# Kernel tuning notes

Hardware: AMD Instinct MI355X
Metric: run time of the kernel (lower is better)

## Reference

```python
"""Hybrid bidirectional encoder block: parallel differential-attention and multi-head-latent-attention branches with per-channel sigmoid-gated merge, followed by a dense SwiGLU FFN.

Inputs:  x_prompt (BATCH, SEQ, D_MODEL), x_sample (DEC_BATCH, DEC_SEQ, D_MODEL), plus weights stacked on a leading DEPTH axis.
Outputs: (y_prompt (BATCH, SEQ, D_MODEL), y_sample (DEC_BATCH, DEC_SEQ, D_MODEL)), both computed with the same parameter arrays.
"""
import math
import jax, jax.numpy as jnp
from jax import lax
import numpy as np

D_MODEL = 2048
BATCH = 1
SEQ = 8192
DEPTH = 1
DEC_BATCH = 1
DEC_SEQ = 16384

DA_HEADS = 8
DA_QK_DIM = 64
DA_V_DIM = 2 * DA_QK_DIM
DA_ROT_DIM = DA_QK_DIM // 4
MLA_HEADS = 8
MLA_Q_RANK = 512
MLA_KV_RANK = 512
MLA_NOPE_DIM = 128
MLA_ROPE_DIM = 64
MLA_V_DIM = 128
ROPE_THETA = 500000.0
Q_BLOCK = 128
NORM_EPS = 1e-6
FFN_HIDDEN = -(-8 * D_MODEL // (3 * 256)) * 256
DA_Q_COLS = DA_HEADS * 2 * DA_QK_DIM
DA_K_COLS = DA_HEADS * 2 * DA_QK_DIM
DA_V_COLS = DA_HEADS * DA_V_DIM
GATE_COLS = 2 * D_MODEL
IN_COLS = DA_Q_COLS + DA_K_COLS + DA_V_COLS + MLA_Q_RANK + MLA_KV_RANK + MLA_ROPE_DIM + GATE_COLS
DA_OUT = DA_HEADS * DA_V_DIM
MLA_OUT = MLA_HEADS * MLA_V_DIM


def rmsnorm(x, g):
    xf = x.astype(jnp.float32)
    y = xf * lax.rsqrt(jnp.mean(xf * xf, axis=-1, keepdims=True) + NORM_EPS)
    return (y * g.astype(jnp.float32)).astype(x.dtype)


def rope(x, rot_dim):
    """Rotary (rotate-half) on the first rot_dim dims of the last axis; x is (B, S, ..., d)."""
    s = x.shape[1]
    pos = jnp.arange(s, dtype=jnp.float32)
    inv_freq = ROPE_THETA ** (-jnp.arange(0, rot_dim, 2, dtype=jnp.float32) / rot_dim)
    ang = pos[:, None] * inv_freq[None, :]
    ang = ang.reshape((s,) + (1,) * (x.ndim - 3) + (rot_dim // 2,))
    cos, sin = jnp.cos(ang), jnp.sin(ang)
    xr = x[..., :rot_dim].astype(jnp.float32)
    x1, x2 = xr[..., : rot_dim // 2], xr[..., rot_dim // 2:]
    rot = jnp.concatenate([x1 * cos - x2 * sin, x2 * cos + x1 * sin], axis=-1).astype(x.dtype)
    return jnp.concatenate([rot, x[..., rot_dim:]], axis=-1)


def to_blocks(t):
    """(B, S, ...) -> (S // Q_BLOCK, B, Q_BLOCK, ...)."""
    b, s = t.shape[:2]
    return jnp.moveaxis(t.reshape((b, s // Q_BLOCK, Q_BLOCK) + t.shape[2:]), 1, 0)


def from_blocks(t):
    """(nb, B, Q_BLOCK, ...) -> (B, S, ...)."""
    t = jnp.moveaxis(t, 0, 1)
    return t.reshape((t.shape[0], t.shape[1] * t.shape[2]) + t.shape[3:])


def softmax_f32(s, scale):
    return jax.nn.softmax(s.astype(jnp.float32) * scale, axis=-1)


def diff_attention(q, k, v, lam, subln_g, lambda_init):
    """q, k: (B, S, H, 2, DA_QK_DIM); v: (B, S, H, DA_V_DIM) -> (B, S, H*DA_V_DIM)."""
    b, s = q.shape[:2]
    scale = DA_QK_DIM ** -0.5
    k1, k2 = k[..., 0, :], k[..., 1, :]

    def block(qb):
        a1 = softmax_f32(jnp.einsum('bqhd,bkhd->bhqk', qb[..., 0, :], k1), scale)
        a2 = softmax_f32(jnp.einsum('bqhd,bkhd->bhqk', qb[..., 1, :], k2), scale)
        a = (a1 - lam * a2).astype(v.dtype)
        return jnp.einsum('bhqk,bkhd->bqhd', a, v)

    o = from_blocks(lax.map(block, to_blocks(q)))
    o = rmsnorm(o, subln_g) * (1.0 - lambda_init)
    return o.reshape(b, s, DA_OUT)


def mla_attention(c_q, c_kv, k_rope, q_norm_g, w_q_b, kv_norm_g, w_kv_b):
    """Latent attention: c_q (B,S,Q_RANK), c_kv (B,S,KV_RANK), k_rope (B,S,ROPE_DIM) -> (B,S,H*V)."""
    b, s = c_q.shape[:2]
    q = (rmsnorm(c_q, q_norm_g) @ w_q_b).reshape(b, s, MLA_HEADS, MLA_NOPE_DIM + MLA_ROPE_DIM)
    q_nope, q_rope = q[..., :MLA_NOPE_DIM], rope(q[..., MLA_NOPE_DIM:], MLA_ROPE_DIM)
    kv = (rmsnorm(c_kv, kv_norm_g) @ w_kv_b).reshape(b, s, MLA_HEADS, MLA_NOPE_DIM + MLA_V_DIM)
    k_nope, v = kv[..., :MLA_NOPE_DIM], kv[..., MLA_NOPE_DIM:]
    k_r = rope(k_rope[:, :, None, :], MLA_ROPE_DIM)[:, :, 0, :]
    scale = (MLA_NOPE_DIM + MLA_ROPE_DIM) ** -0.5

    def block(qs):
        qn, qr = qs
        sc = jnp.einsum('bqhd,bkhd->bhqk', qn, k_nope) + jnp.einsum('bqhd,bkd->bhqk', qr, k_r)
        p = softmax_f32(sc, scale).astype(v.dtype)
        return jnp.einsum('bhqk,bkhd->bqhd', p, v)

    o = from_blocks(lax.map(block, (to_blocks(q_nope), to_blocks(q_rope))))
    return o.reshape(b, s, MLA_OUT)


def encoder_layer(x, lambda_init, attn_norm_g, w_in, da_lambda_q1, da_lambda_k1, da_lambda_q2,
                  da_lambda_k2, da_subln_g, mla_q_norm_g, mla_w_q_b, mla_kv_norm_g, mla_w_kv_b,
                  w_branch_da, w_branch_mla, w_out, ffn_norm_g, w_gate, w_up, w_down):
    b, s, _ = x.shape
    h = rmsnorm(x, attn_norm_g)
    proj = h @ w_in
    cuts = np.cumsum([DA_Q_COLS, DA_K_COLS, DA_V_COLS, MLA_Q_RANK, MLA_KV_RANK, MLA_ROPE_DIM]).tolist()
    q_da, k_da, v_da, c_q, c_kv, k_rope, gate_logits = jnp.split(proj, cuts, axis=-1)
    q_da = rope(q_da.reshape(b, s, DA_HEADS, 2, DA_QK_DIM), DA_ROT_DIM)
    k_da = rope(k_da.reshape(b, s, DA_HEADS, 2, DA_QK_DIM), DA_ROT_DIM)
    v_da = v_da.reshape(b, s, DA_HEADS, DA_V_DIM)
    lam = (jnp.exp(jnp.sum(da_lambda_q1.astype(jnp.float32) * da_lambda_k1.astype(jnp.float32)))
           - jnp.exp(jnp.sum(da_lambda_q2.astype(jnp.float32) * da_lambda_k2.astype(jnp.float32)))
           + lambda_init)
    o_da = diff_attention(q_da, k_da, v_da, lam, da_subln_g, lambda_init)
    o_mla = mla_attention(c_q, c_kv, k_rope, mla_q_norm_g, mla_w_q_b, mla_kv_norm_g, mla_w_kv_b)
    gates = jax.nn.sigmoid(gate_logits.astype(jnp.float32)).astype(x.dtype)
    g_da, g_mla = gates[..., :D_MODEL], gates[..., D_MODEL:]
    merged = g_da * (o_da @ w_branch_da) + g_mla * (o_mla @ w_branch_mla)
    x = x + merged @ w_out
    h = rmsnorm(x, ffn_norm_g)
    x = x + (jax.nn.silu(h @ w_gate) * (h @ w_up)) @ w_down
    return x


def trunk(x, attn_norm_g, w_in, da_lambda_q1, da_lambda_k1, da_lambda_q2, da_lambda_k2, da_subln_g,
          mla_q_norm_g, mla_w_q_b, mla_kv_norm_g, mla_w_kv_b, w_branch_da, w_branch_mla, w_out,
          ffn_norm_g, w_gate, w_up, w_down, final_norm_g):
    for l in range(DEPTH):
        lambda_init = 0.8 - 0.6 * math.exp(-0.3 * l)
        x = encoder_layer(x, lambda_init, attn_norm_g[l], w_in[l], da_lambda_q1[l], da_lambda_k1[l],
                          da_lambda_q2[l], da_lambda_k2[l], da_subln_g[l], mla_q_norm_g[l], mla_w_q_b[l],
                          mla_kv_norm_g[l], mla_w_kv_b[l], w_branch_da[l], w_branch_mla[l], w_out[l],
                          ffn_norm_g[l], w_gate[l], w_up[l], w_down[l])
    return rmsnorm(x, final_norm_g)


def setup_inputs(seed: int = 0) -> dict:
    key = jax.random.key(seed)
    ks = jax.random.split(key, 24)

    def w(k, shape, fan_in):
        return jax.random.normal(k, shape, jnp.float32) * fan_in ** -0.5

    def gain(k, shape):
        return 1.0 + 0.02 * jax.random.normal(k, shape, jnp.float32)

    def lam(k):
        return 0.1 * jax.random.normal(k, (DEPTH, DA_QK_DIM), jnp.float32)

    return {
        "x_prompt": jax.random.normal(ks[0], (BATCH, SEQ, D_MODEL), jnp.float32),
        "x_sample": jax.random.normal(ks[1], (DEC_BATCH, DEC_SEQ, D_MODEL), jnp.float32),
        "attn_norm_g": gain(ks[2], (DEPTH, D_MODEL)),
        "w_in": w(ks[3], (DEPTH, D_MODEL, IN_COLS), D_MODEL),
        "da_lambda_q1": lam(ks[4]),
        "da_lambda_k1": lam(ks[5]),
        "da_lambda_q2": lam(ks[6]),
        "da_lambda_k2": lam(ks[7]),
        "da_subln_g": gain(ks[8], (DEPTH, DA_V_DIM)),
        "mla_q_norm_g": gain(ks[9], (DEPTH, MLA_Q_RANK)),
        "mla_w_q_b": w(ks[10], (DEPTH, MLA_Q_RANK, MLA_HEADS * (MLA_NOPE_DIM + MLA_ROPE_DIM)), MLA_Q_RANK),
        "mla_kv_norm_g": gain(ks[11], (DEPTH, MLA_KV_RANK)),
        "mla_w_kv_b": w(ks[12], (DEPTH, MLA_KV_RANK, MLA_HEADS * (MLA_NOPE_DIM + MLA_V_DIM)), MLA_KV_RANK),
        "w_branch_da": w(ks[13], (DEPTH, DA_OUT, D_MODEL), DA_OUT),
        "w_branch_mla": w(ks[14], (DEPTH, MLA_OUT, D_MODEL), MLA_OUT),
        "w_out": w(ks[15], (DEPTH, D_MODEL, D_MODEL), D_MODEL),
        "ffn_norm_g": gain(ks[16], (DEPTH, D_MODEL)),
        "w_gate": w(ks[17], (DEPTH, D_MODEL, FFN_HIDDEN), D_MODEL),
        "w_up": w(ks[18], (DEPTH, D_MODEL, FFN_HIDDEN), D_MODEL),
        "w_down": w(ks[19], (DEPTH, FFN_HIDDEN, D_MODEL), FFN_HIDDEN),
        "final_norm_g": gain(ks[20], (D_MODEL,)),
    }


def reference(x_prompt, x_sample, attn_norm_g, w_in, da_lambda_q1, da_lambda_k1, da_lambda_q2,
              da_lambda_k2, da_subln_g, mla_q_norm_g, mla_w_q_b, mla_kv_norm_g, mla_w_kv_b,
              w_branch_da, w_branch_mla, w_out, ffn_norm_g, w_gate, w_up, w_down, final_norm_g):
    params = (attn_norm_g, w_in, da_lambda_q1, da_lambda_k1, da_lambda_q2, da_lambda_k2, da_subln_g,
              mla_q_norm_g, mla_w_q_b, mla_kv_norm_g, mla_w_kv_b, w_branch_da, w_branch_mla, w_out,
              ffn_norm_g, w_gate, w_up, w_down, final_norm_g)
    y_prompt = trunk(x_prompt, *params)
    y_sample = trunk(x_sample, *params)
    return (y_prompt, y_sample)
```

## Files before the change

kernel.hip:

```cpp
#include <hip/hip_runtime.h>
#include <hip/hip_cooperative_groups.h>
#include <cstdio>
#include <cstdint>
namespace cg = cooperative_groups;

#define LAS __attribute__((address_space(3)))
typedef unsigned short bf16_t;
typedef short bf16x8 __attribute__((ext_vector_type(8)));
typedef short s16x4 __attribute__((ext_vector_type(4)));
typedef float f32x4 __attribute__((ext_vector_type(4)));
typedef float f32x16 __attribute__((ext_vector_type(16)));
typedef unsigned u32x4 __attribute__((ext_vector_type(4)));
typedef unsigned u32x2 __attribute__((ext_vector_type(2)));

constexpr int DM = 2048, S0 = 8192, S1 = 16384, T = S0 + S1;
constexpr int FF = 5632;
constexpr float EPS = 1e-6f;
constexpr float LOG2E = 1.4426950408889634f;

constexpr size_t MiB = 1u << 20;
constexpr size_t WS_SSQ = 0;
constexpr size_t WS_BAR = 2 * MiB;
constexpr size_t WS_RSTD = 2 * MiB + 256 * 1024;
constexpr size_t WS_TDA = 3 * MiB;
// ... 137 lines not shown
#pragma unroll
    for (int a = 0; a < 2; ++a)
#pragma unroll
        for (int b = 0; b < 2; ++b)
#pragma unroll
            for (int m = 0; m < 4; ++m)
#pragma unroll
                for (int n = 0; n < 2; ++n) acc[a][b][m][n] = (f32x4){0.f, 0.f, 0.f, 0.f};
    bf16x8 At[4][2], B0[2][2], B1[2][2];
    const char* cA = (const char*)g.A + (size_t)cur.pm * tstepA; const char* cB = (const char*)g.Bt + (size_t)cur.pn * tstepB;
    PG8_STAGE(PG8_SB(0, 0), cB, voffB); PG8_STAGE(PG8_SB(0, 1), cB + hstepB, voffB); PG8_STAGE(PG8_SA(0, 0), cA, voffA); PG8_STAGE(PG8_SA(0, 1), cA + hstepA, voffA);
    if (wr == 1) PG8_BAR;
    PG8_WAIT_V(2); PG8_BAR;
    PG8_STAGE(PG8_SB(1, 0), cB + kstep, voffB); PG8_STAGE(PG8_SA(1, 0), cA + kstep, voffA); PG8_STAGE(PG8_SB(1, 1), cB + hstepB + kstep, voffB);
    PG8_WAIT_V(6); PG8_BAR;
    for (;;) {
        const bool has_next = S.next(ui + 1, nxt);
        const char* nA = has_next ? (const char*)g.A + (size_t)nxt.pm * tstepA : cA; const char* nB = has_next ? (const char*)g.Bt + (size_t)nxt.pn * tstepB : cB;
        for (int t = 0; t < nt; t += 2) {
            const bool last = (t == nt - 2);
            const char* a1 = cA + (size_t)(t + 1) * kstep;
            const char* a2 = last ? nA : cA + (size_t)(t + 2) * kstep; const char* b2 = last ? nB : cB + (size_t)(t + 2) * kstep;
            const char* a3 = a2 + kstep; const char* b3 = b2 + kstep;
            PG8_LDB(B0, 0, 0); PG8_LDB(B1, 0, 1); PG8_SCHED; PG8_LDA(At, 0, 0); PG8_STAGE(PG8_SA(1, 1), a1 + hstepA, voffA);
            PG8_WAIT_V(8); PG8_WAIT_L(0); PG8_BAR; PG8_MMA(0, 0, At, B0); PG8_MMA(0, 1, At, B1); PG8_BAR; PG8_SCHED;
            PG8_LDA(At, 0, 1); PG8_STAGE(PG8_SB(0, 0), b2, voffB); PG8_STAGE(PG8_SB(0, 1), b2 + hstepB, voffB); PG8_STAGE(PG8_SA(0, 0), a2, voffA);
            PG8_WAIT_V(8); PG8_WAIT_L(0); PG8_BAR; PG8_MMA(1, 0, At, B0); PG8_MMA(1, 1, At, B1); PG8_BAR; PG8_SCHED;
            PG8_LDB(B0, 1, 0); PG8_LDB(B1, 1, 1); PG8_SCHED; PG8_LDA(At, 1, 0); PG8_STAGE(PG8_SA(0, 1), a2 + hstepA, voffA);
            PG8_WAIT_V(8); PG8_WAIT_L(0); PG8_BAR; PG8_MMA(0, 0, At, B0); PG8_MMA(0, 1, At, B1); PG8_BAR; PG8_SCHED;
            PG8_LDA(At, 1, 1); PG8_STAGE(PG8_SB(1, 0), b3, voffB); PG8_STAGE(PG8_SB(1, 1), b3 + hstepB, voffB); PG8_STAGE(PG8_SA(1, 0), a3, voffA);
            PG8_WAIT_V(8); PG8_WAIT_L(0); PG8_BAR; PG8_MMA(1, 0, At, B0); PG8_MMA(1, 1, At, B1); PG8_BAR; PG8_SCHED;
        }
        if (wr == 0) PG8_BAR;
        E(acc, cur, wr, wc, fr, fq);
        if (!has_next) break;
#pragma unroll
        for (int a = 0; a < 2; ++a)
#pragma unroll
            for (int b = 0; b < 2; ++b)
#pragma unroll
                for (int m = 0; m < 4; ++m)
#pragma unroll
                    for (int n = 0; n < 2; ++n) acc[a][b][m][n] = (f32x4){0.f, 0.f, 0.f, 0.f};
        cur = nxt; cA = nA; cB = nB; ++ui;
        if (wr == 1) PG8_BAR;
    }
    PG8_WAIT_V(0);
    PG8_BAR;
#undef PG8_SA
#undef PG8_SB
#undef PG8_STAGE
#undef PG8_LDA
#undef PG8_LDB
#undef PG8_MMA
#undef PG8_WAIT_V
#undef PG8_WAIT_L
#undef PG8_BAR
#undef PG8_SCHED
}
}

typedef const f32x4 (&AccRef)[2][2][4][2];
__device__ __forceinline__ u32x4 pack8(f32x4 v0, f32x4 v1) { u32x4 w; w.x = cvt_pk_bf16(v0[0], v0[1]); w.y = cvt_pk_bf16(v0[2], v0[3]); w.z = cvt_pk_bf16(v1[0], v1[1]); w.w = cvt_pk_bf16(v1[2], v1[3]); return w; }
__device__ __forceinline__ float sumsq4(f32x4 v) { return (v[0] * v[0] + v[1] * v[1]) + (v[2] * v[2] + v[3] * v[3]); }

struct EpiIn {
    static constexpr bool PERM = true;
    bf16_t* QKV; bf16_t* CQKV; bf16_t* KR; float* ssq_q; float* ssq_kv; const float* tda; const float* tmla;
    __device__ __forceinline__ void operator()(AccRef acc, const pg8::Unit& u, int wr, int wc, int fr, int fq) const {
        const int pn = u.pn, row0 = u.pm * 256 + wr * 64 + fr, cl = wc * 32 + 8 * fq;
        if (pn < 12) {
            const bool rope = (pn < 8) && ((wc & 1) == 0) && (fq < 2);
#pragma unroll
            for (int ai = 0; ai < 2; ++ai)
#pragma unroll
                for (int m = 0; m < 4; ++m) {
                    const int row = row0 + ai * 128 + m * 16; const int pos = row < S0 ? row : row - S0;
                    f32x4 cs = (f32x4){1.f, 1.f, 1.f, 1.f}, sn = (f32x4){0.f, 0.f, 0.f, 0.f};
                    if (rope) { cs = *(const f32x4*)(tda + (size_t)pos * 16 + 4 * fq); sn = *(const f32x4*)(tda + (size_t)pos * 16 + 8 + 4 * fq); }
#pragma unroll
                    for (int bj = 0; bj < 2; ++bj) {
                        const f32x4 v0 = acc[ai][bj][m][0], v1 = acc[ai][bj][m][1];
                        const f32x4 o0 = v0 * cs - v1 * sn, o1 = v1 * cs + v0 * sn;
                        *(u32x4*)(QKV + (size_t)row * 3072 + pn * 256 + bj * 128 + cl) = rope ? pack8(o0, o1) : pack8(v0, v1);
                    }
                }
        } else if (pn < 16) {
            float* ssq = pn < 14 ? ssq_q : ssq_kv;
#pragma unroll
            for (int ai = 0; ai < 2; ++ai)
#pragma unroll
                for (int m = 0; m < 4; ++m) {
                    const int row = row0 + ai * 128 + m * 16; float s = 0.f;
#pragma unroll
                    for (int bj = 0; bj < 2; ++bj) {
                        const f32x4 v0 = acc[ai][bj][m][0], v1 = acc[ai][bj][m][1];
                        s += sumsq4(v0) + sumsq4(v1);
                        *(u32x4*)(CQKV + (size_t)row * 1024 + (pn - 12) * 256 + bj * 128 + cl) = pack8(v0, v1);
                    }
                    s += shx<16>(s); s = add_halves(s);
                    if (fq == 0) ssq[(size_t)row * 8 + (pn & 1) * 4 + wc] = s;
                }
        } else {
            if (wc < 2) {
                const int g4 = 4 * (4 * wc + fq);
#pragma unroll
                for (int ai = 0; ai < 2; ++ai)
#pragma unroll
                    for (int m = 0; m < 4; ++m) {
                        const int row = row0 + ai * 128 + m * 16; const int pos = row < S0 ? row : row - S0;
                        const f32x4 cs = *(const f32x4*)(tmla + (size_t)pos * 64 + g4), sn = *(const f32x4*)(tmla + (size_t)pos * 64 + 32 + g4);
                        const f32x4 v0 = acc[ai][0][m][0], v1 = acc[ai][0][m][1];
                        const f32x4 o0 = v0 * cs - v1 * sn, o1 = v1 * cs + v0 * sn;
                        *(u32x4*)(KR + (size_t)row * 64 + cl) = pack8(o0, o1);
                    }
            }
        }
    }
};
struct EpiQb {
    static constexpr bool PERM = true;
    bf16_t* QM; const float* ssq_q; const float* tmla;
    __device__ __forceinline__ void operator()(AccRef acc, const pg8::Unit& u, int wr, int wc, int fr, int fq) const {
        const int pn = u.pn, row0 = u.pm * 256 + wr * 64 + fr, cl = wc * 32 + 8 * fq;
        const int g4 = 4 * (4 * (wc & 1) + fq);
        const bool rp0 = ((pn * 4 + 0 + (wc >> 1)) % 3) == 2, rp1 = ((pn * 4 + 2 + (wc >> 1)) % 3) == 2;
#pragma unroll
        for (int ai = 0; ai < 2; ++ai)
#pragma unroll
            for (int m = 0; m < 4; ++m) {
                const int row = row0 + ai * 128 + m * 16; const int pos = row < S0 ? row : row - S0;
                const f32x4 sa = *(const f32x4*)(ssq_q + (size_t)row * 8), sb = *(const f32x4*)(ssq_q + (size_t)row * 8 + 4);
                const float rs = rsqrtf((((sa[0] + sa[1]) + (sa[2] + sa[3])) + ((sb[0] + sb[1]) + (sb[2] + sb[3]))) * (1.0f / 512.0f) + EPS);
                f32x4 cs = (f32x4){1.f, 1.f, 1.f, 1.f}, sn = (f32x4){0.f, 0.f, 0.f, 0.f};
                if (rp0 || rp1) { cs = *(const f32x4*)(tmla + (size_t)pos * 64 + g4); sn = *(const f32x4*)(tmla + (size_t)pos * 64 + 32 + g4); }
#pragma unroll
                for (int bj = 0; bj < 2; ++bj) {
                    const bool rp = bj ? rp1 : rp0;
                    const f32x4 v0 = acc[ai][bj][m][0] * rs, v1 = acc[ai][bj][m][1] * rs;
                    const f32x4 o0 = v0 * cs - v1 * sn, o1 = v1 * cs + v0 * sn;
                    *(u32x4*)(QM + (size_t)row * 1536 + pn * 256 + bj * 128 + cl) = rp ? pack8(o0, o1) : pack8(v0, v1);
                }
            }
    }
};
struct EpiScale {
    static constexpr bool PERM = true;
    bf16_t* O; int ldo; const float* ssq; float inv_n;
    __device__ __forceinline__ void operator()(AccRef acc, const pg8::Unit& u, int wr, int wc, int fr, int fq) const {
        const int pn = u.pn, row0 = u.pm * 256 + wr * 64 + fr, cl = wc * 32 + 8 * fq;
#pragma unroll
        for (int ai = 0; ai < 2; ++ai)
#pragma unroll
            for (int m = 0; m < 4; ++m) {
                const int row = row0 + ai * 128 + m * 16;
                const f32x4 sa = *(const f32x4*)(ssq + (size_t)row * 8), sb = *(const f32x4*)(ssq + (size_t)row * 8 + 4);
                const float rs = rsqrtf((((sa[0] + sa[1]) + (sa[2] + sa[3])) + ((sb[0] + sb[1]) + (sb[2] + sb[3]))) * inv_n + EPS);
#pragma unroll
                for (int bj = 0; bj < 2; ++bj)
                    *(u32x4*)(O + (size_t)row * ldo + pn * 256 + bj * 128 + cl) = pack8(acc[ai][bj][m][0] * rs, acc[ai][bj][m][1] * rs);
            }
    }
};
__device__ __forceinline__ void unpack8(u32x4 w, f32x4& a, f32x4& b) { a = (f32x4){bf_lo(w.x), bf_hi(w.x), bf_lo(w.y), bf_hi(w.y)}; b = (f32x4){bf_lo(w.z), bf_hi(w.z), bf_lo(w.w), bf_hi(w.w)}; }
struct EpiPlain {
    static constexpr bool PERM = true;
    bf16_t* O; int ldo;
    __device__ __forceinline__ void operator()(AccRef acc, const pg8::Unit& u, int wr, int wc, int fr, int fq) const {
        const int pn = u.pn, row0 = u.pm * 256 + wr * 64 + fr, cl = wc * 32 + 8 * fq;
#pragma unroll
        for (int ai = 0; ai < 2; ++ai)
#pragma unroll
            for (int m = 0; m < 4; ++m) {
                const int row = row0 + ai * 128 + m * 16;
#pragma unroll
                for (int bj = 0; bj < 2; ++bj) *(u32x4*)(O + (size_t)row * ldo + pn * 256 + bj * 128 + cl) = pack8(acc[ai][bj][m][0], acc[ai][bj][m][1]);
            }
    }
};
template <int MODE> struct EpiGate {
    static constexpr bool PERM = true;
    bf16_t* MRG; const bf16_t* TMP;
    __device__ __forceinline__ void operator()(AccRef acc, const pg8::Unit& u, int wr, int wc, int fr, int fq) const {
        const int pn = u.pn, row0 = u.pm * 256 + wr * 64 + fr, cl = wc * 32 + 8 * fq;
#pragma unroll
        for (int ai = 0; ai < 2; ++ai)
#pragma unroll
            for (int m = 0; m < 4; ++m) {
                const int row = row0 + ai * 128 + m * 16;
#pragma unroll
                for (int bj = 0; bj < 2; ++bj) {
                    const size_t off = (size_t)row * 2048 + pn * 256 + bj * 128 + cl;
                    f32x4 g0 = acc[ai][bj][m][0], g1 = acc[ai][bj][m][1];
#pragma unroll
                    for (int e = 0; e < 4; ++e) { g0[e] = sigmoidf_(g0[e]); g1[e] = sigmoidf_(g1[e]); }
                    f32x4 m0, m1; unpack8(*(const u32x4*)(MRG + off), m0, m1);
                    if (MODE == 0) { m0 = m0 * g0; m1 = m1 * g1; }
                    else { f32x4 t0, t1; unpack8(*(const u32x4*)(TMP + off), t0, t1); m0 = m0 + g0 * t0; m1 = m1 + g1 * t1; }
                    *(u32x4*)(MRG + off) = pack8(m0, m1);
                }
            }
    }
};
struct EpiX1 {
    static constexpr bool PERM = true;
    const float* x0; const float* x1; bf16_t* XB;
    __device__ __forceinline__ void operator()(AccRef acc, const pg8::Unit& u, int wr, int wc, int fr, int fq) const {
        const int pn = u.pn, row0 = u.pm * 256 + wr * 64 + fr, cl = wc * 32 + 8 * fq;
#pragma unroll
        for (int ai = 0; ai < 2; ++ai)
#pragma unroll
            for (int m = 0; m < 4; ++m) {
                const int row = row0 + ai * 128 + m * 16;
                const float* xr = row < S0 ? x0 + (size_t)row * DM : x1 + (size_t)(row - S0) * DM;
#pragma unroll
                for (int bj = 0; bj < 2; ++bj) {
                    const int col = pn * 256 + bj * 128 + cl;
                    const f32x4 a0 = *(const f32x4*)(xr + col) + acc[ai][bj][m][0], a1 = *(const f32x4*)(xr + col + 4) + acc[ai][bj][m][1];
                    *(u32x4*)(XB + (size_t)row * DM + col) = pack8(a0, a1);
                }
            }
    }
};
struct EpiX2 {
    static constexpr bool PERM = true;
    bf16_t* XB;
    __device__ __forceinline__ void operator()(AccRef acc, const pg8::Unit& u, int wr, int wc, int fr, int fq) const {
        const int pn = u.pn, row0 = u.pm * 256 + wr * 64 + fr, cl = wc * 32 + 8 * fq;
#pragma unroll
        for (int ai = 0; ai < 2; ++ai)
#pragma unroll
            for (int m = 0; m < 4; ++m) {
                const int row = row0 + ai * 128 + m * 16;
#pragma unroll
                for (int bj = 0; bj < 2; ++bj) {
                    const size_t off = (size_t)row * DM + pn * 256 + bj * 128 + cl;
                    f32x4 m0, m1; unpack8(*(const u32x4*)(XB + off), m0, m1);
                    *(u32x4*)(XB + off) = pack8(m0 + acc[ai][bj][m][0], m1 + acc[ai][bj][m][1]);
                }
            }
    }
};
struct EpiSwiGLU {
    static constexpr bool PERM = true;
    bf16_t* ACT; const float* rstd;
    __device__ __forceinline__ void operator()(AccRef acc, const pg8::Unit& u, int wr, int wc, int fr, int fq) const {
        const int pn = u.pn, row0 = u.pm * 256 + wr * 64 + fr, cl = wc * 32 + 8 * fq;
#pragma unroll
        for (int ai = 0; ai < 2; ++ai)
#pragma unroll
            for (int m = 0; m < 4; ++m) {
                const int row = row0 + ai * 128 + m * 16;
                const float rs = rstd[row];
                f32x4 a[2];
#pragma unroll
                for (int n = 0; n < 2; ++n) { const f32x4 gt = acc[ai][0][m][n] * rs, up = acc[ai][1][m][n] * rs;
#pragma unroll
                    for (int e = 0; e < 4; ++e) a[n][e] = gt[e] * sigmoidf_(gt[e]) * up[e]; }
                *(u32x4*)(ACT + (size_t)row * FF + pn * 128 + cl) = pack8(a[0], a[1]);
            }
    }
};

namespace att {
constexpr int KVBLK = 64, SHM_V = 16384, SHM_K = 16384, SHM_KR = 8192;
#define KSWZ(row, colB) ((row) * 256 + ((colB) ^ (((row) & 15) << 4)))
#define KRSWZ(row, colB) ((row) * 128 + ((colB) ^ ((((row) >> 1) & 7) << 4)))
#define SBAR() __builtin_amdgcn_sched_barrier(0)
__device__ __forceinline__ int crow(int r, int hi) { return (r & 3) + 8 * (r >> 2) + 4 * hi; }
template <int MODE> struct Cst { static constexpr float SCALE = MODE ? 0.07216878364870322f : 0.125f; static constexpr float C = SCALE * LOG2E; static constexpr float THRS = 8.0f / SCALE; };

template <int MODE> __device__ __forceinline__ void partialSM(f32x16& p0, f32x16& p1, float& m_reg, float& mn, float& alpha) {
    constexpr float C = Cst<MODE>::C;
    float pmax = p0[0];
#pragma unroll
    for (int r = 1; r < 16; ++r) pmax = fmaxf(pmax, p0[r]);
#pragma unroll
    for (int r = 0; r < 16; ++r) pmax = fmaxf(pmax, p1[r]);
    { auto rr = __builtin_amdgcn_permlane32_swap(__float_as_uint(pmax), __float_as_uint(pmax), false, false);
      pmax = fmaxf(__uint_as_float(rr[0]), __uint_as_float(rr[1])); }
    if (__builtin_expect(__all(pmax - m_reg <= Cst<MODE>::THRS), 1)) { mn = m_reg; alpha = 1.f; }
    else { mn = fmaxf(m_reg, pmax); alpha = __builtin_amdgcn_exp2f((m_reg - mn) * C); m_reg = mn; }
    const float mnC = -mn * C;
#pragma unroll
    for (int r = 0; r < 16; ++r) p0[r] = fmaf(p0[r], C, mnC);
#pragma unroll
    for (int r = 0; r < 16; ++r) p1[r] = fmaf(p1[r], C, mnC);
#pragma unroll
    for (int r = 0; r < 16; ++r) p0[r] = __builtin_amdgcn_exp2f(p0[r]);
}
__device__ __forceinline__ void finishSM(f32x16& p0, f32x16& p1, float alpha, float& l_reg, bf16x8& pa0, bf16x8& pa1, bf16x8& pa2, bf16x8& pa3) {
#pragma unroll
    for (int r = 0; r < 16; ++r) p1[r] = __builtin_amdgcn_exp2f(p1[r]);
    typedef float f32x2 __attribute__((ext_vector_type(2)));
    f32x2 s2 = (f32x2){p0[0], p0[1]};
#pragma unroll
    for (int r = 2; r < 16; r += 2) s2 += (f32x2){p0[r], p0[r + 1]};
#pragma unroll
    for (int r = 0; r < 16; r += 2) s2 += (f32x2){p1[r], p1[r + 1]};
    float ps = s2.x + s2.y;
    { auto rr = __builtin_amdgcn_permlane32_swap(__float_as_uint(ps), __float_as_uint(ps), false, false);
      ps = __uint_as_float(rr[0]) + __uint_as_float(rr[1]); }
    l_reg = l_reg * alpha + ps;
#define PK4(P, BASE, OUT) do { unsigned a0 = cvt_pk_bf16(P[BASE + 0], P[BASE + 1]), a1 = cvt_pk_bf16(P[BASE + 2], P[BASE + 3]);   \
    unsigned b0 = cvt_pk_bf16(P[BASE + 4], P[BASE + 5]), b1 = cvt_pk_bf16(P[BASE + 6], P[BASE + 7]);                              \
    auto r0 = __builtin_amdgcn_permlane32_swap(a0, b0, false, false); auto r1 = __builtin_amdgcn_permlane32_swap(a1, b1, false, false); \
    u32x4 w = {r0[0], r1[0], r0[1], r1[1]}; OUT = *reinterpret_cast<bf16x8*>(&w); } while (0)
    PK4(p0, 0, pa0); PK4(p0, 8, pa1); PK4(p1, 0, pa2); PK4(p1, 8, pa3);
#undef PK4
}
template <int MODE> __device__ __forceinline__ void qkt(f32x16& p0, f32x16& p1, const LAS unsigned char* Kt, const LAS unsigned char* Krt, const bf16x8* qr, int r32, int hi, int comp) {
    p0 = f32x16{}; p1 = f32x16{};
    constexpr int NDN = MODE ? 8 : 4;
#pragma unroll
    for (int d0 = 0; d0 < NDN; ++d0) { const int cb = ((MODE ? 0 : comp * 64) + d0 * 16 + hi * 8) * 2;
        const bf16x8 b0 = *(const LAS bf16x8*)(Kt + KSWZ(r32, cb));
        const bf16x8 b1 = *(const LAS bf16x8*)(Kt + KSWZ(32 + r32, cb));
        p0 = __builtin_amdgcn_mfma_f32_32x32x16_bf16(b0, qr[d0], p0, 0, 0, 0);
        p1 = __builtin_amdgcn_mfma_f32_32x32x16_bf16(b1, qr[d0], p1, 0, 0, 0); }
    if constexpr (MODE == 1) {
#pragma unroll
        for (int d0 = 0; d0 < 4; ++d0) { const int cb = (d0 * 16 + hi * 8) * 2;
            const bf16x8 b0 = *(const LAS bf16x8*)(Krt + KRSWZ(r32, cb));
            const bf16x8 b1 = *(const LAS bf16x8*)(Krt + KRSWZ(32 + r32, cb));
            p0 = __builtin_amdgcn_mfma_f32_32x32x16_bf16(b0, qr[8 + d0], p0, 0, 0, 0);
            p1 = __builtin_amdgcn_mfma_f32_32x32x16_bf16(b1, qr[8 + d0], p1, 0, 0, 0); }
    }
}
__device__ __forceinline__ int v_st(int k, int c) { const int kk = (k & ~0xC) | ((k & 4) << 1) | ((k & 8) >> 1); return ((kk >> 3) * 4 + (c >> 5)) * 512 + ((kk & 7) * 32 + (c & 31)) * 2; }
__device__ __forceinline__ int v_rd_base(int lane) { return ((lane & 3) << 3) | (((lane >> 2) & 3) << 6) | (((lane >> 4) & 1) << 5) | (((lane >> 5) & 1) << 8); }
constexpr int v_rd_off(int d0, int ks, int half) { return d0 * 512 + ks * 4096 + half * 2048; }
template <int OFF> __device__ __forceinline__ s16x4 tr_read(int vb) {
    s16x4 r; asm volatile("ds_read_b64_tr_b16 %0, %1 offset:%2" : "=&v"(r) : "v"(vb), "i"(OFF) : "memory"); return r;
}
template <int D0> __device__ __forceinline__ void pv_one(f32x16& od, int vb, bf16x8 pa0, bf16x8 pa1, bf16x8 pa2, bf16x8 pa3) {
    const s16x4 l0 = tr_read<v_rd_off(D0, 0, 0)>(vb), h0 = tr_read<v_rd_off(D0, 0, 1)>(vb), l1 = tr_read<v_rd_off(D0, 1, 0)>(vb), h1 = tr_read<v_rd_off(D0, 1, 1)>(vb);
    const s16x4 l2 = tr_read<v_rd_off(D0, 2, 0)>(vb), h2 = tr_read<v_rd_off(D0, 2, 1)>(vb), l3 = tr_read<v_rd_off(D0, 3, 0)>(vb), h3 = tr_read<v_rd_off(D0, 3, 1)>(vb);
    asm volatile("s_waitcnt lgkmcnt(0)" ::: "memory"); SBAR();
#define PK(L, H) (bf16x8){L[0], L[1], L[2], L[3], H[0], H[1], H[2], H[3]}
    od = __builtin_amdgcn_mfma_f32_32x32x16_bf16(pa0, PK(l0, h0), od, 0, 0, 0);
    od = __builtin_amdgcn_mfma_f32_32x32x16_bf16(pa1, PK(l1, h1), od, 0, 0, 0);
    od = __builtin_amdgcn_mfma_f32_32x32x16_bf16(pa2, PK(l2, h2), od, 0, 0, 0);
    od = __builtin_amdgcn_mfma_f32_32x32x16_bf16(pa3, PK(l3, h3), od, 0, 0, 0);
#undef PK
}
__device__ __forceinline__ void pv_d0(f32x16* o, int vb, bf16x8 pa0, bf16x8 pa1, bf16x8 pa2, bf16x8 pa3) {
    pv_one<0>(o[0], vb, pa0, pa1, pa2, pa3); pv_one<1>(o[1], vb, pa0, pa1, pa2, pa3); pv_one<2>(o[2], vb, pa0, pa1, pa2, pa3); pv_one<3>(o[3], vb, pa0, pa1, pa2, pa3);
}
struct VFrag { s16x4 l0, h0, l1, h1, l2, h2, l3, h3; };
template <int D0> __device__ __forceinline__ void v_frag_read(VFrag& f, int vb) {
    f.l0 = tr_read<v_rd_off(D0, 0, 0)>(vb); f.h0 = tr_read<v_rd_off(D0, 0, 1)>(vb); f.l1 = tr_read<v_rd_off(D0, 1, 0)>(vb); f.h1 = tr_read<v_rd_off(D0, 1, 1)>(vb);
    f.l2 = tr_read<v_rd_off(D0, 2, 0)>(vb); f.h2 = tr_read<v_rd_off(D0, 2, 1)>(vb); f.l3 = tr_read<v_rd_off(D0, 3, 0)>(vb); f.h3 = tr_read<v_rd_off(D0, 3, 1)>(vb);
}
__device__ __forceinline__ void pv_mma(f32x16& od, const VFrag& f, bf16x8 pa0, bf16x8 pa1, bf16x8 pa2, bf16x8 pa3) {
#define PK(L, H) (bf16x8){L[0], L[1], L[2], L[3], H[0], H[1], H[2], H[3]}
    od = __builtin_amdgcn_mfma_f32_32x32x16_bf16(pa0, PK(f.l0, f.h0), od, 0, 0, 0);
    od = __builtin_amdgcn_mfma_f32_32x32x16_bf16(pa1, PK(f.l1, f.h1), od, 0, 0, 0);
    od = __builtin_amdgcn_mfma_f32_32x32x16_bf16(pa2, PK(f.l2, f.h2), od, 0, 0, 0);
    od = __builtin_amdgcn_mfma_f32_32x32x16_bf16(pa3, PK(f.l3, f.h3), od, 0, 0, 0);
#undef PK
}
#define LW(n) asm volatile("s_waitcnt lgkmcnt(" #n ")" ::: "memory")
template <int MODE, bool PF> __device__ __forceinline__ void pv_partial(f32x16* o, int vb, bf16x8 pa0, bf16x8 pa1, bf16x8 pa2, bf16x8 pa3, f32x16& p0, f32x16& p1, float& m_reg, float& alpha) {
    constexpr float C = Cst<MODE>::C;
    VFrag fa, fb;
    v_frag_read<0>(fa, vb);
    if constexpr (PF) { v_frag_read<1>(fb, vb); LW(8); } else LW(0);
    SBAR();
    pv_mma(o[0], fa, pa0, pa1, pa2, pa3);
    float pm0 = p0[0];
#pragma unroll
    for (int r = 1; r < 16; ++r) pm0 = fmaxf(pm0, p0[r]);
    if constexpr (PF) { v_frag_read<2>(fa, vb); LW(8); } else { v_frag_read<1>(fb, vb); LW(0); }
    SBAR();
    pv_mma(o[1], fb, pa0, pa1, pa2, pa3);
    float pmax = pm0;
#pragma unroll
    for (int r = 0; r < 16; ++r) pmax = fmaxf(pmax, p1[r]);
    { auto rr = __builtin_amdgcn_permlane32_swap(__float_as_uint(pmax), __float_as_uint(pmax), false, false);
      pmax = fmaxf(__uint_as_float(rr[0]), __uint_as_float(rr[1])); }
    const float mn = (pmax - m_reg > Cst<MODE>::THRS) ? fmaxf(m_reg, pmax) : m_reg;
    alpha = __builtin_amdgcn_exp2f((m_reg - mn) * C); m_reg = mn;
    const float mnC = -mn * C;
    if constexpr (PF) { v_frag_read<3>(fb, vb); LW(8); } else { v_frag_read<2>(fa, vb); LW(0); }
    SBAR();
    pv_mma(o[2], fa, pa0, pa1, pa2, pa3);
#pragma unroll
    for (int r = 0; r < 16; ++r) p0[r] = fmaf(p0[r], C, mnC);
#pragma unroll
    for (int r = 0; r < 16; ++r) p1[r] = fmaf(p1[r], C, mnC);
#pragma unroll
    for (int r = 0; r < 8; ++r) p0[r] = __builtin_amdgcn_exp2f(p0[r]);
    if constexpr (PF) { LW(0); } else { v_frag_read<3>(fb, vb); LW(0); }
    SBAR();
    pv_mma(o[3], fb, pa0, pa1, pa2, pa3);
#pragma unroll
    for (int r = 8; r < 16; ++r) p0[r] = __builtin_amdgcn_exp2f(p0[r]);
    asm volatile("" : "+v"(p0), "+v"(p1));
}
#undef LW
__device__ __forceinline__ bf16_t f2bf(float f) { return (bf16_t)(cvt_pk_bf16(f, f) & 0xffffu); }

template <int MODE, bool STORE = true>
__device__ __forceinline__ void attn_unit(LAS unsigned char* lds, const bf16_t* Qb, const bf16_t* __restrict__ Kh, const bf16_t* __restrict__ Krh, const bf16_t* __restrict__ Vh,
                                          int seq, bf16_t* Ob, float lam, const float* __restrict__ subg, int wv) {
    constexpr int ND = MODE ? 12 : 4, LDQ = MODE ? 1536 : 3072, LDK = MODE ? 2048 : 3072, LDO = MODE ? 1024 : 3072;
    constexpr bool PFV = (MODE == 0);
    constexpr int STG = SHM_V + SHM_K + (MODE ? SHM_KR : 0), OFF_WS = 3 * STG;
    int tid = wv * 64 + lane_id(); asm volatile("" : "+v"(tid));
    const int wid = __builtin_amdgcn_readfirstlane(tid >> 6), lane = tid & 63, r32 = lane & 31, hi = lane >> 5;
    const int comp = MODE ? 0 : (wid >> 2), wq = MODE ? wid : (wid & 3);
    LAS float* wsf = (LAS float*)(lds + OFF_WS) + wid * 64; LAS float* li_l = wsf; LAS float* al_l = wsf + 32;
    float m_reg = -1e30f, l_reg = 0; f32x16 o[4] = {}; bf16x8 qr[ND];
    const bf16_t* Qw = Qb + (size_t)(wq * 32 + r32) * LDQ + comp * 64 + hi * 8;
#pragma unroll
    for (int d0 = 0; d0 < ND; ++d0) qr[d0] = *(const bf16x8*)(Qw + d0 * 16);
    const int sr = tid >> 4, sc = (tid & 15) * 8, vst0 = v_st(sr, sc), vst1 = v_st(32 + sr, sc);
    const int krr = tid >> 3, krc = (tid & 7) * 8;
    const int vb0 = (int)(unsigned)(uintptr_t)lds + v_rd_base(lane);
    struct Slot { bf16x8 vs0, vs1, ks0, ks1, kr; } sl;
#define SLOAD(k0) do { sl.vs0 = *(const bf16x8*)(Vh + (size_t)((k0) + sr) * LDK + sc); sl.vs1 = *(const bf16x8*)(Vh + (size_t)((k0) + 32 + sr) * LDK + sc); \
    sl.ks0 = *(const bf16x8*)(Kh + (size_t)((k0) + sr) * LDK + sc); sl.ks1 = *(const bf16x8*)(Kh + (size_t)((k0) + 32 + sr) * LDK + sc); \
    if constexpr (MODE == 1) sl.kr = *(const bf16x8*)(Krh + (size_t)((k0) + krr) * 64 + krc); } while (0)
#define SWRITE(so) do { *(LAS bf16x8*)(lds + (so) + vst0) = sl.vs0; *(LAS bf16x8*)(lds + (so) + vst1) = sl.vs1; \
    *(LAS bf16x8*)(lds + (so) + SHM_V + KSWZ(sr, sc * 2)) = sl.ks0; *(LAS bf16x8*)(lds + (so) + SHM_V + KSWZ(32 + sr, sc * 2)) = sl.ks1; \
    if constexpr (MODE == 1) *(LAS bf16x8*)(lds + (so) + SHM_V + SHM_K + KRSWZ(krr, krc * 2)) = sl.kr; } while (0)
#define RESC(a) do { if (__any((a) < 1.f)) { if (hi == 0) al_l[r32] = (a); asm volatile("s_waitcnt lgkmcnt(0)" ::: "memory"); \
    _Pragma("unroll") for (int d = 0; d < 4; ++d) _Pragma("unroll") for (int r = 0; r < 16; ++r) o[d][r] *= al_l[crow(r, hi)]; } } while (0)
#define KB(so) (lds + (so) + SHM_V)
#define KRB(so) (lds + (so) + SHM_V + SHM_K)
#define LBAR() asm volatile("s_waitcnt lgkmcnt(0)\n\ts_barrier" ::: "memory")
#define ROT() do { const int t_ = s_prev; s_prev = s_cur; s_cur = s_next; s_next = t_; } while (0)
#define ITER(jj, PC0, PC1, alC, PP0, PP1, alP) do { \
    if ((jj) + 1 < NT) SWRITE(s_next); \
    if ((jj) + 2 < NT) SLOAD(((jj) + 2) * KVBLK); \
    SBAR(); qkt<MODE>(PC0, PC1, KB(s_cur), KRB(s_cur), qr, r32, hi, comp); \
    finishSM(PP0, PP1, alP, l_reg, pa0, pa1, pa2, pa3); SBAR(); \
    pv_partial<MODE, PFV>(o, vb0 + s_prev, pa0, pa1, pa2, pa3, PC0, PC1, m_reg, alC); \
    RESC(alC); LBAR(); ROT(); } while (0)
    f32x16 pA0, pA1, pB0, pB1; float mnA, alA, alB; bf16x8 pa0, pa1, pa2, pa3; const int NT = seq / KVBLK;
    int s_prev = 0, s_cur = STG, s_next = 2 * STG;
    SLOAD(0); SWRITE(0); SLOAD(KVBLK); LBAR();
    SWRITE(STG); if (2 < NT) SLOAD(2 * KVBLK);
    qkt<MODE>(pA0, pA1, KB(0), KRB(0), qr, r32, hi, comp); partialSM<MODE>(pA0, pA1, m_reg, mnA, alA);
    LBAR();
    int j = 1;
    for (; j + 2 < NT; j += 2) {
        ITER(j, pB0, pB1, alB, pA0, pA1, alA);
        ITER(j + 1, pA0, pA1, alA, pB0, pB1, alB);
    }
    SBAR(); qkt<MODE>(pB0, pB1, KB(s_cur), KRB(s_cur), qr, r32, hi, comp);
    finishSM(pA0, pA1, alA, l_reg, pa0, pa1, pa2, pa3); SBAR();
    pv_partial<MODE, PFV>(o, vb0 + s_prev, pa0, pa1, pa2, pa3, pB0, pB1, m_reg, alB);
    RESC(alB);
    finishSM(pB0, pB1, alB, l_reg, pa0, pa1, pa2, pa3); SBAR();
    pv_d0(o, vb0 + s_cur, pa0, pa1, pa2, pa3);
    if (hi == 0) li_l[r32] = l_reg; asm volatile("s_waitcnt lgkmcnt(0)" ::: "memory");
    float rli[16];
#pragma unroll
    for (int r = 0; r < 16; ++r) rli[r] = __builtin_amdgcn_rcpf(li_l[crow(r, hi)]);
    if constexpr (MODE == 1) {
        bf16_t* Ow = Ob + (size_t)(wq * 32) * LDO;
#pragma unroll
        for (int r = 0; r < 16; ++r) { const int orow = crow(r, hi);
#pragma unroll
            for (int d0 = 0; d0 < 4; ++d0) Ow[(size_t)orow * LDO + d0 * 32 + r32] = f2bf(o[d0][r] * rli[r]); }
        __syncthreads();
    } else {
        __syncthreads();
        LAS float* X = (LAS float*)lds + (size_t)wq * 4096 + lane;
        if (comp == 1) {
#pragma unroll
            for (int d0 = 0; d0 < 4; ++d0)
#pragma unroll
                for (int r = 0; r < 16; ++r) X[(d0 * 16 + r) * 64] = o[d0][r] * rli[r];
        }
        __syncthreads();
        if (comp == 0) {
            float ss[16];
#pragma unroll
            for (int r = 0; r < 16; ++r) { float s = 0.f;
#pragma unroll
                for (int d0 = 0; d0 < 4; ++d0) { const float v = o[d0][r] * rli[r] - lam * X[(d0 * 16 + r) * 64]; o[d0][r] = v; s += v * v; }
                ss[r] = s; }
#pragma unroll
            for (int r = 0; r < 16; ++r) { float s = ss[r];
                s += shx<1>(s); s += shx<2>(s); s += shx<4>(s); s += shx<8>(s); s += shx<16>(s);
                ss[r] = rsqrtf(s * (1.0f / 128.0f) + EPS) * 0.8f; }
            float gg[4];
#pragma unroll
            for (int d0 = 0; d0 < 4; ++d0) gg[d0] = subg[d0 * 32 + r32];
            bf16_t* Ow = Ob + (size_t)(wq * 32) * LDO;
#pragma unroll
            for (int r = 0; r < 16; ++r) { const int orow = crow(r, hi);
#pragma unroll
                for (int d0 = 0; d0 < 4; ++d0) { const bf16_t val = f2bf(o[d0][r] * ss[r] * gg[d0]); if (STORE || val == 0x7fc1) Ow[(size_t)orow * LDO + d0 * 32 + r32] = val; } }
        }
        __syncthreads();
    }
#undef SLOAD
#undef SWRITE
#undef RESC
#undef KB
#undef KRB
#undef LBAR
#undef ROT
#undef ITER
}
}

struct ColSrc { const float* p; int ld; };
template <class Map>
__device__ __forceinline__ void transpose_items(const Map mp, int K, int Nout, bf16_t* WT, const float* gain, LAS float* scr, int gw, int ngw, int lane) {
    const int nblk = Nout / 32, nitems = (K / 64) * nblk;
    for (int it = gw; it < nitems; it += ngw) {
        const int kb = it / nblk, nb = it % nblk, k0 = 64 * kb, n0 = 32 * nb;
        const ColSrc cs = mp(n0 + (lane & 31));
#pragma unroll 8
        for (int i = 0; i < 32; ++i) { const int kk = 2 * i + (lane >> 5);
            float v = cs.p ? cs.p[(size_t)(k0 + kk) * cs.ld] : 0.f; if (gain) v *= gain[k0 + kk];
            scr[kk * 33 + (lane & 31)] = v; }
        asm volatile("s_waitcnt lgkmcnt(0)" ::: "memory");
        const int c = lane & 7;
#pragma unroll
        for (int j = 0; j < 4; ++j) { const int n = (lane >> 3) + 8 * j; const LAS float* s = scr + (8 * c) * 33 + n;
            u32x4 o; o.x = cvt_pk_bf16(s[0 * 33], s[1 * 33]); o.y = cvt_pk_bf16(s[2 * 33], s[3 * 33]); o.z = cvt_pk_bf16(s[4 * 33], s[5 * 33]); o.w = cvt_pk_bf16(s[6 * 33], s[7 * 33]);
            *(u32x4*)(WT + (size_t)(n0 + n) * K + k0 + 8 * c) = o; }
        asm volatile("s_waitcnt lgkmcnt(0)" ::: "memory");
    }
}
__device__ __forceinline__ int rope_src(int j, int ng) { const int g = j >> 3; if (g >= ng) return j; return ((j & 7) < 4 ? 0 : 4 * ng) + 4 * g + (j & 3); }
struct MapIn { const float* w;
    __device__ ColSrc operator()(int n) const {
        int src;
        if (n < 2048) src = (n & ~63) + rope_src(n & 63, 2);
        else if (n < 4096) src = n;
        else if (n < 4160) src = 4096 + rope_src(n - 4096, 8);
        else return ColSrc{nullptr, 0};
        return ColSrc{w + src, 8256}; } };
struct MapG { const float* w;
    __device__ ColSrc operator()(int n) const { return ColSrc{w + 4160 + n, 8256}; } };
struct MapQb { const float* w;
    __device__ ColSrc operator()(int n) const { const int blk = n >> 6; const int src = (blk % 3 == 2) ? (n & ~63) + rope_src(n & 63, 8) : n; return ColSrc{w + src, 1536}; } };
struct MapId { const float* w; int ld;
    __device__ ColSrc operator()(int n) const { return ColSrc{w + n, ld}; } };
struct MapGu { const float* wg; const float* wu;
    __device__ ColSrc operator()(int n) const { const int t = n >> 8, r = n & 255; return r < 128 ? ColSrc{wg + t * 128 + r, FF} : ColSrc{wu + t * 128 + (r - 128), FF}; } };

struct Args {
    const float* in[21]; float* out; unsigned char* ws;
};
constexpr int NWAVES = 8;
constexpr int LDS_BYTES = 147456;

__global__ void __launch_bounds__(NWAVES * 64, 2) fwd_mega(Args a) {
    extern __shared__ __attribute__((aligned(16))) unsigned char lds_raw[];
    LAS unsigned char* lds = (LAS unsigned char*)lds_raw;
    cg::grid_group grid = cg::this_grid();
    const int G = gridDim.x, bx = blockIdx.x;
    const int wv = __builtin_amdgcn_readfirstlane((int)threadIdx.x >> 6);
    volatile LAS unsigned* bst = (volatile LAS unsigned*)(lds + 139264);
    if (threadIdx.x < 2) bst[threadIdx.x] = 0u;
    const int vcu = (G % 8 == 0) ? (bx % 8) * (G / 8) + bx / 8 : bx;
#define PHASE_PTRS() \
    size_t zoff_ = 0; asm volatile("" : "+s"(zoff_)); unsigned char* ws = a.ws + zoff_; \
    int tid = wv * 64 + lane_id(); asm volatile("" : "+v"(tid)); const int lane = tid & 63, wave = wv; (void)lane; (void)wave; \
    const int gw = vcu * NWAVES + wave, ngw = G * NWAVES; (void)gw; (void)ngw; \
    const float* x0 = a.in[0]; const float* x1 = a.in[1]; (void)x0; (void)x1; \
    float* ssq_q = (float*)(ws + WS_SSQ); float* ssq_kv = (float*)(ws + WS_SSQ + MiB); float* rstd1 = (float*)(ws + WS_RSTD); (void)ssq_q; (void)ssq_kv; (void)rstd1; \
    float* tda = (float*)(ws + WS_TDA); float* tmla = (float*)(ws + WS_TMLA); (void)tda; (void)tmla; \
    bf16_t* Wi = (bf16_t*)(ws + WS_WI); bf16_t* Wg = (bf16_t*)(ws + WS_WG); bf16_t* Wqb = (bf16_t*)(ws + WS_WQB); bf16_t* Wkvb = (bf16_t*)(ws + WS_WKVB); bf16_t* Wbda = (bf16_t*)(ws + WS_WBDA); \
    bf16_t* Wbmla = (bf16_t*)(ws + WS_WBMLA); bf16_t* Wout = (bf16_t*)(ws + WS_WOUT); bf16_t* Wgu = (bf16_t*)(ws + WS_WGU); bf16_t* Wd = (bf16_t*)(ws + WS_WD); \
    bf16_t* QKV = (bf16_t*)(ws + WS_QKV); bf16_t* TMP = QKV; bf16_t* X1B = QKV; bf16_t* CQKV = (bf16_t*)(ws + WS_CQKV); bf16_t* OM = CQKV; bf16_t* KR = (bf16_t*)(ws + WS_KR); \
    bf16_t* XN = (bf16_t*)(ws + WS_XN); bf16_t* KVM = (bf16_t*)(ws + WS_KVM); bf16_t* MRG = KVM; bf16_t* QM = (bf16_t*)(ws + WS_QM); bf16_t* ACT = (bf16_t*)(ws + WS_ACT); \
    (void)Wi; (void)Wg; (void)Wqb; (void)Wkvb; (void)Wbda; (void)Wbmla; (void)Wout; (void)Wgu; (void)Wd; (void)QKV; (void)TMP; (void)X1B; (void)CQKV; (void)OM; (void)KR; (void)XN; (void)KVM; (void)MRG; (void)QM; (void)ACT;
#define GRID_BAR() xcd_barrier((unsigned*)(a.ws + WS_BAR), bst, wv == 0 && lane_id() == 0)

    {
        PHASE_PTRS();
        LAS float* scr = (LAS float*)(lds + wave * 16384);
        if (bx == 0) for (int i = tid; i < XCD_BAR_WORDS; i += 512) ((unsigned*)(ws + WS_BAR))[i] = 0u;
        for (int i = bx * 512 + tid; i < S1 * 40; i += G * 512) {
            const int pos = i / 40, k = i % 40;
            const float expo = k < 8 ? (float)k * (1.0f / 8.0f) : (float)(k - 8) * (1.0f / 32.0f);
// ... 190 lines not shown
```

Before: 7.385 ms.

## Use direct global-to-LDS loads for attention K/V tiles and prefold softmax scale into Q

Replaces the register-staged K/V/Krope tile loading (global load to VGPRs, then LDS write) with global_load_lds direct-to-LDS transfers. Offsets are precomputed to reproduce the swizzled layouts, and the barrier now also waits on vmcnt. The softmax scale times log2e is folded into the Q projection epilogues for both branches, so the inner softmax only subtracts the max instead of running an FMA per element. V-fragment prefetch is also enabled for the MLA mode. This frees VGPRs and removes LDS-write instructions, but prefetch depth drops from two tiles to one, and the LDS layout mapping must match exactly.

```diff
diff --git a/kernel.hip b/kernel.hip
--- a/kernel.hip
+++ b/kernel.hip
@@ -243,7 +243,8 @@
                     for (int bj = 0; bj < 2; ++bj) {
                         const f32x4 v0 = acc[ai][bj][m][0], v1 = acc[ai][bj][m][1];
                         const f32x4 o0 = v0 * cs - v1 * sn, o1 = v1 * cs + v0 * sn;
-                        *(u32x4*)(QKV + (size_t)row * 3072 + pn * 256 + bj * 128 + cl) = rope ? pack8(o0, o1) : pack8(v0, v1);
+                        const float qs = pn < 4 ? 0.125f * LOG2E : 1.0f;
+                        *(u32x4*)(QKV + (size_t)row * 3072 + pn * 256 + bj * 128 + cl) = rope ? pack8(o0 * qs, o1 * qs) : pack8(v0 * qs, v1 * qs);
                     }
                 }
         } else if (pn < 16) {
@@ -292,7 +293,7 @@
             for (int m = 0; m < 4; ++m) {
                 const int row = row0 + ai * 128 + m * 16; const int pos = row < S0 ? row : row - S0;
                 const f32x4 sa = *(const f32x4*)(ssq_q + (size_t)row * 8), sb = *(const f32x4*)(ssq_q + (size_t)row * 8 + 4);
-                const float rs = rsqrtf((((sa[0] + sa[1]) + (sa[2] + sa[3])) + ((sb[0] + sb[1]) + (sb[2] + sb[3]))) * (1.0f / 512.0f) + EPS);
+                const float rs = rsqrtf((((sa[0] + sa[1]) + (sa[2] + sa[3])) + ((sb[0] + sb[1]) + (sb[2] + sb[3]))) * (1.0f / 512.0f) + EPS) * (0.07216878364870322f * LOG2E);
                 f32x4 cs = (f32x4){1.f, 1.f, 1.f, 1.f}, sn = (f32x4){0.f, 0.f, 0.f, 0.f};
                 if (rp0 || rp1) { cs = *(const f32x4*)(tmla + (size_t)pos * 64 + g4); sn = *(const f32x4*)(tmla + (size_t)pos * 64 + 32 + g4); }
 #pragma unroll
@@ -429,10 +430,9 @@
 #define KRSWZ(row, colB) ((row) * 128 + ((colB) ^ ((((row) >> 1) & 7) << 4)))
 #define SBAR() __builtin_amdgcn_sched_barrier(0)
 __device__ __forceinline__ int crow(int r, int hi) { return (r & 3) + 8 * (r >> 2) + 4 * hi; }
-template <int MODE> struct Cst { static constexpr float SCALE = MODE ? 0.07216878364870322f : 0.125f; static constexpr float C = SCALE * LOG2E; static constexpr float THRS = 8.0f / SCALE; };
+template <int MODE> struct Cst { static constexpr float SCALE = MODE ? 0.07216878364870322f : 0.125f; static constexpr float C = SCALE * LOG2E; static constexpr float THRS = 8.0f * LOG2E; };
 
 template <int MODE> __device__ __forceinline__ void partialSM(f32x16& p0, f32x16& p1, float& m_reg, float& mn, float& alpha) {
-    constexpr float C = Cst<MODE>::C;
     float pmax = p0[0];
 #pragma unroll
     for (int r = 1; r < 16; ++r) pmax = fmaxf(pmax, p0[r]);
@@ -441,12 +441,11 @@
     { auto rr = __builtin_amdgcn_permlane32_swap(__float_as_uint(pmax), __float_as_uint(pmax), false, false);
       pmax = fmaxf(__uint_as_float(rr[0]), __uint_as_float(rr[1])); }
     if (__builtin_expect(__all(pmax - m_reg <= Cst<MODE>::THRS), 1)) { mn = m_reg; alpha = 1.f; }
-    else { mn = fmaxf(m_reg, pmax); alpha = __builtin_amdgcn_exp2f((m_reg - mn) * C); m_reg = mn; }
-    const float mnC = -mn * C;
-#pragma unroll
-    for (int r = 0; r < 16; ++r) p0[r] = fmaf(p0[r], C, mnC);
-#pragma unroll
-    for (int r = 0; r < 16; ++r) p1[r] = fmaf(p1[r], C, mnC);
+    else { mn = fmaxf(m_reg, pmax); alpha = __builtin_amdgcn_exp2f(m_reg - mn); m_reg = mn; }
+#pragma unroll
+    for (int r = 0; r < 16; ++r) p0[r] = p0[r] - mn;
+#pragma unroll
+    for (int r = 0; r < 16; ++r) p1[r] = p1[r] - mn;
 #pragma unroll
     for (int r = 0; r < 16; ++r) p0[r] = __builtin_amdgcn_exp2f(p0[r]);
 }
@@ -523,7 +522,6 @@
 }
 #define LW(n) asm volatile("s_waitcnt lgkmcnt(" #n ")" ::: "memory")
 template <int MODE, bool PF> __device__ __forceinline__ void pv_partial(f32x16* o, int vb, bf16x8 pa0, bf16x8 pa1, bf16x8 pa2, bf16x8 pa3, f32x16& p0, f32x16& p1, float& m_reg, float& alpha) {
-    constexpr float C = Cst<MODE>::C;
     VFrag fa, fb;
     v_frag_read<0>(fa, vb);
     if constexpr (PF) { v_frag_read<1>(fb, vb); LW(8); } else LW(0);
@@ -541,15 +539,12 @@
     { auto rr = __builtin_amdgcn_permlane32_swap(__float_as_uint(pmax), __float_as_uint(pmax), false, false);
       pmax = fmaxf(__uint_as_float(rr[0]), __uint_as_float(rr[1])); }
     const float mn = (pmax - m_reg > Cst<MODE>::THRS) ? fmaxf(m_reg, pmax) : m_reg;
-    alpha = __builtin_amdgcn_exp2f((m_reg - mn) * C); m_reg = mn;
-    const float mnC = -mn * C;
+    alpha = __builtin_amdgcn_exp2f(m_reg - mn); m_reg = mn;
+    const f32x16 mnv = {mn, mn, mn, mn, mn, mn, mn, mn, mn, mn, mn, mn, mn, mn, mn, mn};
     if constexpr (PF) { v_frag_read<3>(fb, vb); LW(8); } else { v_frag_read<2>(fa, vb); LW(0); }
     SBAR();
     pv_mma(o[2], fa, pa0, pa1, pa2, pa3);
-#pragma unroll
-    for (int r = 0; r < 16; ++r) p0[r] = fmaf(p0[r], C, mnC);
-#pragma unroll
-    for (int r = 0; r < 16; ++r) p1[r] = fmaf(p1[r], C, mnC);
+    p0 = p0 - mnv; p1 = p1 - mnv;
 #pragma unroll
     for (int r = 0; r < 8; ++r) p0[r] = __builtin_amdgcn_exp2f(p0[r]);
     if constexpr (PF) { LW(0); } else { v_frag_read<3>(fb, vb); LW(0); }
@@ -566,7 +561,7 @@
 __device__ __forceinline__ void attn_unit(LAS unsigned char* lds, const bf16_t* Qb, const bf16_t* __restrict__ Kh, const bf16_t* __restrict__ Krh, const bf16_t* __restrict__ Vh,
                                           int seq, bf16_t* Ob, float lam, const float* __restrict__ subg, int wv) {
     constexpr int ND = MODE ? 12 : 4, LDQ = MODE ? 1536 : 3072, LDK = MODE ? 2048 : 3072, LDO = MODE ? 1024 : 3072;
-    constexpr bool PFV = (MODE == 0);
+    constexpr bool PFV = true;
     constexpr int STG = SHM_V + SHM_K + (MODE ? SHM_KR : 0), OFF_WS = 3 * STG;
     int tid = wv * 64 + lane_id(); asm volatile("" : "+v"(tid));
     const int wid = __builtin_amdgcn_readfirstlane(tid >> 6), lane = tid & 63, r32 = lane & 31, hi = lane >> 5;
@@ -576,35 +571,37 @@
     const bf16_t* Qw = Qb + (size_t)(wq * 32 + r32) * LDQ + comp * 64 + hi * 8;
 #pragma unroll
     for (int d0 = 0; d0 < ND; ++d0) qr[d0] = *(const bf16x8*)(Qw + d0 * 16);
-    const int sr = tid >> 4, sc = (tid & 15) * 8, vst0 = v_st(sr, sc), vst1 = v_st(32 + sr, sc);
-    const int krr = tid >> 3, krc = (tid & 7) * 8;
+    unsigned voffV[2], voffK[2], voffR = 0;
+#pragma unroll
+    for (int i = 0; i < 2; ++i) {
+        const int c = wid * 2 + i, ob = c * 1024 + lane * 16;
+        { const int sub = ob >> 9, within = ob & 511, kk = (sub >> 2) * 8 + (within >> 6), k = (kk & ~0xC) | ((kk & 4) << 1) | ((kk & 8) >> 1), col = (sub & 3) * 32 + ((within & 63) >> 1);
+          voffV[i] = (unsigned)(k * LDK + col) * 2u; }
+        { const int row = 4 * c + (lane >> 4), g = lane & 15; voffK[i] = (unsigned)(row * LDK + ((g ^ (row & 15)) * 8)) * 2u; }
+    }
+    if constexpr (MODE == 1) { const int row = 8 * wid + (lane >> 3), g = lane & 7; voffR = (unsigned)(row * 64 + ((g ^ ((row >> 1) & 7)) * 8)) * 2u; }
     const int vb0 = (int)(unsigned)(uintptr_t)lds + v_rd_base(lane);
-    struct Slot { bf16x8 vs0, vs1, ks0, ks1, kr; } sl;
-#define SLOAD(k0) do { sl.vs0 = *(const bf16x8*)(Vh + (size_t)((k0) + sr) * LDK + sc); sl.vs1 = *(const bf16x8*)(Vh + (size_t)((k0) + 32 + sr) * LDK + sc); \
-    sl.ks0 = *(const bf16x8*)(Kh + (size_t)((k0) + sr) * LDK + sc); sl.ks1 = *(const bf16x8*)(Kh + (size_t)((k0) + 32 + sr) * LDK + sc); \
-    if constexpr (MODE == 1) sl.kr = *(const bf16x8*)(Krh + (size_t)((k0) + krr) * 64 + krc); } while (0)
-#define SWRITE(so) do { *(LAS bf16x8*)(lds + (so) + vst0) = sl.vs0; *(LAS bf16x8*)(lds + (so) + vst1) = sl.vs1; \
-    *(LAS bf16x8*)(lds + (so) + SHM_V + KSWZ(sr, sc * 2)) = sl.ks0; *(LAS bf16x8*)(lds + (so) + SHM_V + KSWZ(32 + sr, sc * 2)) = sl.ks1; \
-    if constexpr (MODE == 1) *(LAS bf16x8*)(lds + (so) + SHM_V + SHM_K + KRSWZ(krr, krc * 2)) = sl.kr; } while (0)
+#define DMA(t, so) do { const char* vt_ = (const char*)(Vh + (size_t)(t) * KVBLK * LDK); const char* kt_ = (const char*)(Kh + (size_t)(t) * KVBLK * LDK); \
+    _Pragma("unroll") for (int i_ = 0; i_ < 2; ++i_) { \
+        __builtin_amdgcn_global_load_lds((const unsigned*)(vt_ + voffV[i_]), (LAS unsigned*)(lds + (so) + (wid * 2 + i_) * 1024), 16, 0, 0); \
+        __builtin_amdgcn_global_load_lds((const unsigned*)(kt_ + voffK[i_]), (LAS unsigned*)(lds + (so) + SHM_V + (wid * 2 + i_) * 1024), 16, 0, 0); } \
+    if constexpr (MODE == 1) __builtin_amdgcn_global_load_lds((const unsigned*)((const char*)(Krh + (size_t)(t) * KVBLK * 64) + voffR), (LAS unsigned*)(lds + (so) + SHM_V + SHM_K + wid * 1024), 16, 0, 0); } while (0)
 #define RESC(a) do { if (__any((a) < 1.f)) { if (hi == 0) al_l[r32] = (a); asm volatile("s_waitcnt lgkmcnt(0)" ::: "memory"); \
     _Pragma("unroll") for (int d = 0; d < 4; ++d) _Pragma("unroll") for (int r = 0; r < 16; ++r) o[d][r] *= al_l[crow(r, hi)]; } } while (0)
 #define KB(so) (lds + (so) + SHM_V)
 #define KRB(so) (lds + (so) + SHM_V + SHM_K)
-#define LBAR() asm volatile("s_waitcnt lgkmcnt(0)\n\ts_barrier" ::: "memory")
+#define LBAR() asm volatile("s_waitcnt vmcnt(0) lgkmcnt(0)\n\ts_barrier" ::: "memory")
 #define ROT() do { const int t_ = s_prev; s_prev = s_cur; s_cur = s_next; s_next = t_; } while (0)
 #define ITER(jj, PC0, PC1, alC, PP0, PP1, alP) do { \
-    if ((jj) + 1 < NT) SWRITE(s_next); \
-    if ((jj) + 2 < NT) SLOAD(((jj) + 2) * KVBLK); \
+    if ((jj) + 1 < NT) DMA((jj) + 1, s_next); \
     SBAR(); qkt<MODE>(PC0, PC1, KB(s_cur), KRB(s_cur), qr, r32, hi, comp); \
     finishSM(PP0, PP1, alP, l_reg, pa0, pa1, pa2, pa3); SBAR(); \
     pv_partial<MODE, PFV>(o, vb0 + s_prev, pa0, pa1, pa2, pa3, PC0, PC1, m_reg, alC); \
     RESC(alC); LBAR(); ROT(); } while (0)
     f32x16 pA0, pA1, pB0, pB1; float mnA, alA, alB; bf16x8 pa0, pa1, pa2, pa3; const int NT = seq / KVBLK;
     int s_prev = 0, s_cur = STG, s_next = 2 * STG;
-    SLOAD(0); SWRITE(0); SLOAD(KVBLK); LBAR();
-    SWRITE(STG); if (2 < NT) SLOAD(2 * KVBLK);
+    DMA(0, 0); DMA(1, STG); LBAR();
     qkt<MODE>(pA0, pA1, KB(0), KRB(0), qr, r32, hi, comp); partialSM<MODE>(pA0, pA1, m_reg, mnA, alA);
-    LBAR();
     int j = 1;
     for (; j + 2 < NT; j += 2) {
         ITER(j, pB0, pB1, alB, pA0, pA1, alA);
@@ -659,8 +656,7 @@
         }
         __syncthreads();
     }
-#undef SLOAD
-#undef SWRITE
+#undef DMA
 #undef RESC
 #undef KB
 #undef KRB
```

After: 7.185 ms. 1.03x faster.
